# Optimization experiments

Hardware: AMD Instinct MI355X
Metric: run time of the kernel (lower is better)

Reference implementation:

```python
import jax, jax.numpy as jnp
from jax import lax

D_MODEL = 1024
BATCH = 1
SEQ = 16384
DEPTH = 4

GRID_W = 64
CTX_LEN = 256
N_MIXERS = 4
CTX_READERS = (0, 2)
N_PER_MIXER = tuple((DEPTH - k + N_MIXERS - 1) // N_MIXERS for k in range(N_MIXERS))
N_MOD = 9
D_FF = 2816
EPS = 1e-6
Q_BLOCK = 128
MLA_HEADS = 8
MLA_Q_LORA = 384
MLA_KV_LORA = 256
MLA_NOPE = 128
MLA_ROPE = 64
MLA_V = 128
MLA_SCALE = (MLA_NOPE + MLA_ROPE) ** -0.5
ROPE_BASE = 10000.0
ROPE_PAIRS_PER_AXIS = MLA_ROPE // 4
POOL_WINDOWS = (2, 4, 8, 16)
POOL_GROUPS = 4
POOL_GROUP = D_MODEL // POOL_GROUPS
NA_HEADS = 16
NA_HEAD_DIM = D_MODEL // NA_HEADS
NA_ROWS = 8
NA_COLS = 16
NA_SCALE = NA_HEAD_DIM ** -0.5
CONV_WIDTH = 3


def rms_norm(x):
    xf = x.astype(jnp.float32)
    return (xf * lax.rsqrt(jnp.mean(xf * xf, axis=-1, keepdims=True) + EPS)).astype(x.dtype)


def modulate(x, shift, scale):
    return rms_norm(x) * (1 + scale) + shift


def ada_params(cond, w, b):
    m = jax.nn.silu(cond) @ w + b
    return jnp.split(m[:, None, :], N_MOD, axis=-1)


def swiglu(h, w_in, w_out):
    g, u = jnp.split(h @ w_in, 2, axis=-1)
    return (jax.nn.silu(g) * u) @ w_out


def axial_rope_angles(T):
    t = jnp.arange(T)
    row = (t // GRID_W).astype(jnp.float32)
    col = (t % GRID_W).astype(jnp.float32)
    freqs = ROPE_BASE ** (-jnp.arange(ROPE_PAIRS_PER_AXIS, dtype=jnp.float32) / ROPE_PAIRS_PER_AXIS)
    return jnp.concatenate([row[:, None] * freqs, col[:, None] * freqs], axis=-1)


def rope_2d(x, ang):
    shape = (1, ang.shape[0]) + (1,) * (x.ndim - 3) + (ang.shape[1],)
    cos = jnp.cos(ang).reshape(shape)
    sin = jnp.sin(ang).reshape(shape)
    xp = x.astype(jnp.float32).reshape(x.shape[:-1] + (-1, 2))
    x0, x1 = xp[..., 0], xp[..., 1]
    out = jnp.stack([x0 * cos - x1 * sin, x0 * sin + x1 * cos], axis=-1)
    return out.reshape(x.shape).astype(x.dtype)


def mla_attention(qn, qr, kn, kr, v):
    B, T, H, _ = qn.shape
    blk = min(Q_BLOCK, T)
    nb = T // blk

    def to_blocks(a):
        return jnp.moveaxis(a.reshape((B, nb, blk) + a.shape[2:]), 1, 0)

    def one_block(qs):
        qn_b, qr_b = qs
        s = (jnp.einsum('bqhd,bkhd->bhqk', qn_b, kn) + jnp.einsum('bqhr,bkr->bhqk', qr_b, kr)) * MLA_SCALE
        p = jax.nn.softmax(s.astype(jnp.float32), axis=-1).astype(v.dtype)
        return jnp.einsum('bhqk,bkhd->bqhd', p, v)

    o = lax.map(one_block, (to_blocks(qn), to_blocks(qr)))
    return jnp.moveaxis(o, 0, 1).reshape(B, T, H * MLA_V)


def mla_mixer(hx, hc, ang, ctx_out, w_dq, g_dq, w_uq, w_dkv, g_dkv, w_uk, w_uv, g_qn, g_qr, g_kn, g_kr, w_o):
    def queries(h):
        cq = rms_norm(h @ w_dq) * g_dq
        q = jnp.einsum('btr,rhd->bthd', cq, w_uq)
        return rms_norm(q[..., :MLA_NOPE]) * g_qn, rms_norm(q[..., MLA_NOPE:]) * g_qr

    def keys_values(h):
        kv = h @ w_dkv
        ckv = rms_norm(kv[..., :MLA_KV_LORA]) * g_dkv
        kn = rms_norm(jnp.einsum('btr,rhd->bthd', ckv, w_uk)) * g_kn
        kr = rms_norm(kv[..., MLA_KV_LORA:]) * g_kr
        v = jnp.einsum('btr,rhd->bthd', ckv, w_uv)
        return kn, kr, v

    qn, qr = queries(hx)
    qr = rope_2d(qr, ang)
    kn, kr, v = keys_values(hx)
    kr = rope_2d(kr, ang)
    kn_c, kr_c, v_c = keys_values(hc)
    o = mla_attention(qn, qr,
                      jnp.concatenate([kn_c, kn], axis=1),
                      jnp.concatenate([kr_c, kr], axis=1),
                      jnp.concatenate([v_c, v], axis=1))
    yx = o @ w_o
    yc = None
    if ctx_out:
        qn_c, qr_c = queries(hc)
        yc = mla_attention(qn_c, qr_c, kn_c, kr_c, v_c) @ w_o
    return yx, yc


def pool_mixer(h, w_pool, scale):
    B, T, D = h.shape
    hg = h.reshape(B, T, POOL_GROUPS, POOL_GROUP)
    hf = hg.astype(jnp.float32)
    cs = jnp.concatenate([jnp.zeros((B, 1, POOL_GROUPS, POOL_GROUP), jnp.float32), jnp.cumsum(hf, axis=1)], axis=1)
    t = jnp.arange(T)[:, None]
    half = jnp.array(POOL_WINDOWS, dtype=jnp.int32)[None, :] // 2
    lo = jnp.clip(t - half, 0, T)
    hi = jnp.clip(t + half, 0, T)
    g_idx = jnp.arange(POOL_GROUPS)
    win_sum = cs[:, hi, g_idx] - cs[:, lo, g_idx]
    mean = win_sum / (hi - lo).astype(jnp.float32)[None, :, :, None]
    y = (mean - hf).astype(h.dtype)
    return jnp.einsum('btgc,gcd->btgd', y, w_pool).reshape(B, T, D) * scale


def dense_attention(q, k, v, scale):
    s = jnp.einsum('bqhd,bkhd->bhqk', q, k) * scale
    p = jax.nn.softmax(s.astype(jnp.float32), axis=-1).astype(v.dtype)
    return jnp.einsum('bhqk,bkhd->bqhd', p, v)


def na_mixer(hx, hc, ctx_out, w_qkv, g_q, g_k, rpb, w_o):
    B, S, D = hx.shape
    rows = S // GRID_W
    kr_win = min(NA_ROWS, rows)
    w = w_qkv.reshape(D, 3, NA_HEADS, NA_HEAD_DIM)
    pl = jnp.einsum('btd,dnhe->btnhe', hx, w)
    q = rms_norm(pl[:, :, 0]) * g_q
    k = rms_norm(pl[:, :, 1]) * g_k
    v = pl[:, :, 2]
    pc = jnp.einsum('btd,dnhe->btnhe', hc, w[:, 1:])
    k_c = rms_norm(pc[:, :, 0]) * g_k
    v_c = pc[:, :, 1]

    qg = q.reshape(B, rows, GRID_W, NA_HEADS, NA_HEAD_DIM)
    kg = k.reshape(B, rows, GRID_W, NA_HEADS, NA_HEAD_DIM)
    vg = v.reshape(B, rows, GRID_W, NA_HEADS, NA_HEAD_DIM)
    cols = jnp.arange(GRID_W)
    col_start = jnp.clip(cols - NA_COLS // 2, 0, GRID_W - NA_COLS)
    col_idx = col_start[:, None] + jnp.arange(NA_COLS)[None, :]
    dc_idx = col_idx - cols[:, None] + (NA_COLS - 1)
    n_loc = kr_win * NA_COLS

    def one_row(r):
        rs = jnp.clip(r - kr_win // 2, 0, rows - kr_win)
        q_r = lax.dynamic_index_in_dim(qg, r, axis=1, keepdims=False)
        k_sel = lax.dynamic_slice_in_dim(kg, rs, kr_win, axis=1)[:, :, col_idx]
        v_sel = lax.dynamic_slice_in_dim(vg, rs, kr_win, axis=1)[:, :, col_idx]
        dr_idx = rs + jnp.arange(kr_win) - r + (NA_ROWS - 1)
        bias = rpb[:, dr_idx[:, None, None], dc_idx[None, :, :]].transpose(0, 2, 1, 3)
        s_loc = jnp.einsum('bqhd,biqjhd->bhqij', q_r, k_sel) * NA_SCALE + bias
        s_ctx = jnp.einsum('bqhd,bkhd->bhqk', q_r, k_c) * NA_SCALE
        s = jnp.concatenate([s_loc.reshape(B, NA_HEADS, GRID_W, n_loc), s_ctx], axis=-1)
        p = jax.nn.softmax(s.astype(jnp.float32), axis=-1).astype(v.dtype)
        p_loc = p[..., :n_loc].reshape(B, NA_HEADS, GRID_W, kr_win, NA_COLS)
        return (jnp.einsum('bhqij,biqjhd->bqhd', p_loc, v_sel)
                + jnp.einsum('bhqk,bkhd->bqhd', p[..., n_loc:], v_c))

    o = lax.map(one_row, jnp.arange(rows))
    yx = jnp.moveaxis(o, 0, 1).reshape(B, S, D) @ w_o
    yc = None
    if ctx_out:
        q_c = rms_norm(jnp.einsum('btd,dhe->bthe', hc, w[:, 0])) * g_q
        yc = dense_attention(q_c, k_c, v_c, NA_SCALE).reshape(hc.shape) @ w_o
    return yx, yc


def conv_mixer(h, w_in, w_conv, w_out):
    b_gate, c_gate, u = jnp.split(h @ w_in, 3, axis=-1)
    z = lax.conv_general_dilated(c_gate * u, w_conv[:, None, :], window_strides=(1,),
                                 padding=((CONV_WIDTH // 2, CONV_WIDTH // 2),),
                                 dimension_numbers=('NWC', 'WIO', 'NWC'),
                                 feature_group_count=h.shape[-1])
    return (b_gate * z) @ w_out


def setup_inputs(seed: int = 0) -> dict:
    key = jax.random.key(seed)
    ks = iter(jax.random.split(key, 40))
    D = D_MODEL
    nA, nB, nC, nD = N_PER_MIXER

    def nrm(shape, scale):
        return scale * jax.random.normal(next(ks), shape, jnp.float32)

    def gain(shape):
        return 1.0 + 0.02 * jax.random.normal(next(ks), shape, jnp.float32)

    return {
        "x": nrm((BATCH, SEQ, D), 1.0),
        "c": nrm((BATCH, D), 1.0),
        "ctx": nrm((BATCH, CTX_LEN, D), 1.0),
        "c_ctx": nrm((D,), 1.0),
        "mod_w": nrm((DEPTH, D, N_MOD * D), 0.5 * D ** -0.5),
        "mod_b": nrm((DEPTH, N_MOD * D), 0.01),
        "ffn_w_in": nrm((DEPTH, 2, D, 2 * D_FF), D ** -0.5),
        "ffn_w_out": nrm((DEPTH, 2, D_FF, D), D_FF ** -0.5),
        "mla_w_dq": nrm((nA, D, MLA_Q_LORA), D ** -0.5),
        "mla_g_dq": gain((nA, MLA_Q_LORA)),
        "mla_w_uq": nrm((nA, MLA_Q_LORA, MLA_HEADS, MLA_NOPE + MLA_ROPE), MLA_Q_LORA ** -0.5),
        "mla_w_dkv": nrm((nA, D, MLA_KV_LORA + MLA_ROPE), D ** -0.5),
        "mla_g_dkv": gain((nA, MLA_KV_LORA)),
        "mla_w_uk": nrm((nA, MLA_KV_LORA, MLA_HEADS, MLA_NOPE), MLA_KV_LORA ** -0.5),
        "mla_w_uv": nrm((nA, MLA_KV_LORA, MLA_HEADS, MLA_V), MLA_KV_LORA ** -0.5),
        "mla_g_qn": gain((nA, MLA_NOPE)),
        "mla_g_qr": gain((nA, MLA_ROPE)),
        "mla_g_kn": gain((nA, MLA_NOPE)),
        "mla_g_kr": gain((nA, MLA_ROPE)),
        "mla_w_o": nrm((nA, MLA_HEADS * MLA_V, D), (MLA_HEADS * MLA_V) ** -0.5),
        "pool_w": nrm((nB, POOL_GROUPS, POOL_GROUP, POOL_GROUP), POOL_GROUP ** -0.5),
        "pool_scale": 1.0 + 0.1 * jax.random.normal(next(ks), (nB, D), jnp.float32),
        "na_w_qkv": nrm((nC, D, 3 * NA_HEADS * NA_HEAD_DIM), D ** -0.5),
        "na_g_q": gain((nC, NA_HEAD_DIM)),
        "na_g_k": gain((nC, NA_HEAD_DIM)),
        "na_rpb": nrm((nC, NA_HEADS, 2 * NA_ROWS - 1, 2 * NA_COLS - 1), 0.1),
        "na_w_o": nrm((nC, NA_HEADS * NA_HEAD_DIM, D), (NA_HEADS * NA_HEAD_DIM) ** -0.5),
        "conv_w_in": nrm((nD, D, 3 * D), D ** -0.5),
        "conv_w": nrm((nD, CONV_WIDTH, D), CONV_WIDTH ** -0.5),
        "conv_w_out": nrm((nD, D, D), D ** -0.5),
    }


def reference(x, c, ctx, c_ctx, mod_w, mod_b, ffn_w_in, ffn_w_out,
              mla_w_dq, mla_g_dq, mla_w_uq, mla_w_dkv, mla_g_dkv, mla_w_uk, mla_w_uv,
              mla_g_qn, mla_g_qr, mla_g_kn, mla_g_kr, mla_w_o,
              pool_w, pool_scale,
              na_w_qkv, na_g_q, na_g_k, na_rpb, na_w_o,
              conv_w_in, conv_w, conv_w_out):
    B, S, _ = x.shape
    ang = axial_rope_angles(S)
    h_ctx = ctx
    for i in range(DEPTH):
        kind = i % N_MIXERS
        j = i // N_MIXERS
        reads_ctx = kind in CTX_READERS
        ctx_after = any((l % N_MIXERS) in CTX_READERS for l in range(i + 1, DEPTH))
        ctx_live = reads_ctx or ctx_after
        mx = ada_params(c, mod_w[i], mod_b[i])
        x = x + 0.5 * mx[2] * swiglu(modulate(x, mx[0], mx[1]), ffn_w_in[i, 0], ffn_w_out[i, 0])
        hx = modulate(x, mx[3], mx[4])
        hc = None
        if ctx_live:
# ... rest of the reference not shown
```

## Files before the change

### kernel.hip

```cpp
#include <hip/hip_runtime.h>
#include <hip/hip_cooperative_groups.h>
#include <cstdio>
#include <cstdint>
namespace cg = cooperative_groups;
__device__ __forceinline__ int opaque_tid() { int t = (int)threadIdx.x; asm volatile("" : "+v"(t)); return t; }
#define LAS __attribute__((address_space(3)))
#define XB_TMO      128
#define XB_XCNT(j)  (256  + 64 * (j))
#define XB_XSUB(j)  (1280 + 64 * (j))
#define XB_XGEN(j)  (2304 + 64 * (j))
#define XB_TOP      3328
#define XB_TOPGEN   3392
#define XCD_BAR_WORDS 3456
#define XB_SPIN_CAP (1u << 18)

__device__ __forceinline__ unsigned xb_ld(unsigned* p)              { return __hip_atomic_load(p, __ATOMIC_RELAXED, __HIP_MEMORY_SCOPE_AGENT); }
__device__ __forceinline__ unsigned xb_add(unsigned* p, unsigned v) { return __hip_atomic_fetch_add(p, v, __ATOMIC_RELAXED, __HIP_MEMORY_SCOPE_AGENT); }
__device__ __forceinline__ unsigned xb_xcc_id() { return (unsigned)__builtin_amdgcn_s_getreg((3 << 11) | 20) & 0xFu; }
#define XB_SPIN(cond, bar) do { unsigned _sp = 0; while (cond) { __builtin_amdgcn_s_sleep(1); \
    if ((++_sp & 255u) == 0u) { if (xb_ld(&(bar)[XB_TMO])) break; if (_sp > XB_SPIN_CAP) { atomicAdd(&(bar)[XB_TMO], 1u); break; } } } } while (0)

struct XcdBarrier {
    unsigned* bar; unsigned x;
    volatile LAS unsigned* st;
// ... 218 lines not shown
    for (int o = 1; o < 64; o <<= 1) v += __shfl_xor(v, o);
    return v;
}
#define LDS_WAIT() asm volatile("s_waitcnt lgkmcnt(0)" ::: "memory")

constexpr size_t al256(size_t x) { return (x + 255) & ~(size_t)255; }
constexpr size_t WS_X = 0;
constexpr size_t WS_H = WS_X + al256((size_t)MT * D * 4);
constexpr size_t WS_BIG = WS_H + al256((size_t)MT * D * 2);
constexpr size_t WS_MIX = WS_BIG + al256((size_t)MT * 3072 * 2);
constexpr size_t WS_DQKV = WS_MIX + al256((size_t)MT * D * 2);
constexpr size_t WS_CQN = WS_DQKV + al256((size_t)MT * 768 * 2);
constexpr size_t WS_CKVN = WS_CQN + al256((size_t)MT * 384 * 2);
constexpr size_t WS_QF = WS_CKVN + al256((size_t)MT * 256 * 2);
constexpr size_t WS_KF = WS_QF + al256((size_t)8 * MT * 192 * 2);
constexpr size_t WS_VT = WS_KF + al256((size_t)8 * MT * 192 * 2);
constexpr size_t WS_MODP = WS_VT + al256((size_t)1024 * MT * 2);
constexpr size_t WS_MOD = WS_MODP + al256((size_t)4 * 32 * 2 * 9216 * 4);
constexpr size_t WS_WIN = WS_MOD + al256((size_t)4 * 2 * 9216 * 4);
constexpr size_t WS_WOUT = WS_WIN + al256((size_t)8 * 5632 * 1024 * 2);
constexpr size_t WS_MLA_DQKV = WS_WOUT + al256((size_t)8 * 1024 * 2816 * 2);
constexpr size_t WS_MLA_UQ = WS_MLA_DQKV + al256((size_t)768 * 1024 * 2);
constexpr size_t WS_MLA_UK = WS_MLA_UQ + al256((size_t)1536 * 384 * 2);
constexpr size_t WS_MLA_UVT = WS_MLA_UK + al256((size_t)1024 * 256 * 2);
constexpr size_t WS_MLA_O = WS_MLA_UVT + al256((size_t)1024 * 256 * 2);
constexpr size_t WS_POOL = WS_MLA_O + al256((size_t)1024 * 1024 * 2);
constexpr size_t WS_NA_QK = WS_POOL + al256((size_t)1024 * 1024 * 2);
constexpr size_t WS_NA_VT = WS_NA_QK + al256((size_t)2048 * 1024 * 2);
constexpr size_t WS_NA_O = WS_NA_VT + al256((size_t)1024 * 1024 * 2);
constexpr size_t WS_CV_IN = WS_NA_O + al256((size_t)1024 * 1024 * 2);
constexpr size_t WS_CV_OUT = WS_CV_IN + al256((size_t)3072 * 1024 * 2);
constexpr size_t WS_BAR = WS_CV_OUT + al256((size_t)1024 * 1024 * 2);
constexpr size_t WS_END = WS_BAR + al256((size_t)XCD_BAR_WORDS * 4);

struct EpiStore {
    static constexpr bool PERM = true, AFTER_DRAIN = false;
    bf16_t* O; int ldc; int row_base;
    __device__ __forceinline__ void operator()(const f32x4 (&acc)[2][2][4][2], const Unit& u, int wr, int wc, int fr, int fq) const {
        const int row0 = row_base + u.pm * 256 + wr * 64 + fr, col0 = u.pn * 256 + wc * 32 + 8 * fq;
#pragma unroll
        for (int ai = 0; ai < 2; ++ai)
#pragma unroll
            for (int m = 0; m < 4; ++m) { bf16_t* rowp = O + (size_t)(row0 + ai * 128 + m * 16) * ldc + col0;
#pragma unroll
                for (int bj = 0; bj < 2; ++bj) { const f32x4 v0 = acc[ai][bj][m][0], v1 = acc[ai][bj][m][1];
                    u32x4 w; w.x = pk2(v0[0], v0[1]); w.y = pk2(v0[2], v0[3]); w.z = pk2(v1[0], v1[1]); w.w = pk2(v1[2], v1[3]);
                    *(u32x4*)(rowp + bj * 128) = w; } }
    }
};
__device__ __forceinline__ float silu_f(float g) { return g * __builtin_amdgcn_rcpf(1.f + __expf(-g)); }
struct EpiSwiglu {
    static constexpr bool PERM = true, AFTER_DRAIN = false;
    bf16_t* O; int ldc; int row_base;
    __device__ __forceinline__ void operator()(const f32x4 (&acc)[2][2][4][2], const Unit& u, int wr, int wc, int fr, int fq) const {
        const int row0 = row_base + u.pm * 256 + wr * 64 + fr, col0 = u.pn * 128 + wc * 32 + 8 * fq;
#pragma unroll
        for (int ai = 0; ai < 2; ++ai)
#pragma unroll
            for (int m = 0; m < 4; ++m) { bf16_t* rowp = O + (size_t)(row0 + ai * 128 + m * 16) * ldc + col0;
                const f32x4 g0 = acc[ai][0][m][0], g1 = acc[ai][0][m][1], u0 = acc[ai][1][m][0], u1 = acc[ai][1][m][1];
                u32x4 w;
                w.x = pk2(silu_f(g0[0]) * u0[0], silu_f(g0[1]) * u0[1]); w.y = pk2(silu_f(g0[2]) * u0[2], silu_f(g0[3]) * u0[3]);
                w.z = pk2(silu_f(g1[0]) * u1[0], silu_f(g1[1]) * u1[1]); w.w = pk2(silu_f(g1[2]) * u1[2], silu_f(g1[3]) * u1[3]);
                *(u32x4*)rowp = w; }
    }
};
struct EpiResid {
    static constexpr bool PERM = true, AFTER_DRAIN = false;
    const float* xin; float* xout; const float* gate; float coef; int row_base; int out_row_off; int in_row_off;
    __device__ __forceinline__ void operator()(const f32x4 (&acc)[2][2][4][2], const Unit& u, int wr, int wc, int fr, int fq) const {
        const int row0 = row_base + u.pm * 256 + wr * 64 + fr, col0 = u.pn * 256 + wc * 32 + 8 * fq;
        f32x4 gv[2][2];
#pragma unroll
        for (int bj = 0; bj < 2; ++bj)
#pragma unroll
            for (int n = 0; n < 2; ++n) gv[bj][n] = *(const f32x4*)(gate + col0 + bj * 128 + 4 * n) * coef;
#pragma unroll
        for (int ai = 0; ai < 2; ++ai)
#pragma unroll
            for (int m = 0; m < 4; ++m) { const int row = row0 + ai * 128 + m * 16;
                const float* xi = xin + (size_t)(row - in_row_off) * D + col0; float* xo = xout + (size_t)(row - out_row_off) * D + col0;
#pragma unroll
                for (int bj = 0; bj < 2; ++bj)
#pragma unroll
                    for (int n = 0; n < 2; ++n) { const f32x4 xv = *(const f32x4*)(xi + bj * 128 + 4 * n);
                        *(f32x4*)(xo + bj * 128 + 4 * n) = xv + gv[bj][n] * acc[ai][bj][m][n]; } }
    }
};
struct EpiNaQK {
    static constexpr bool PERM = true, AFTER_DRAIN = false;
    bf16_t* QN; bf16_t* KN; const float* g_q; const float* g_k; float qscale;
    __device__ __forceinline__ void operator()(const f32x4 (&acc)[2][2][4][2], const Unit& u, int wr, int wc, int fr, int fq) const {
        const int hh = u.pn * 4 + wc; const bool isq = hh < 16; const int h = hh & 15;
        const float* g = isq ? g_q : g_k; const float sc = isq ? qscale : 1.f;
        bf16_t* outb = (isq ? QN : KN) + (size_t)h * MT * 64;
        f32x4 gv[2][2];
#pragma unroll
        for (int bj = 0; bj < 2; ++bj)
#pragma unroll
            for (int n = 0; n < 2; ++n) gv[bj][n] = *(const f32x4*)(g + 32 * bj + 8 * fq + 4 * n) * sc;
        const int row0 = u.pm * 256 + wr * 64 + fr;
#pragma unroll
        for (int ai = 0; ai < 2; ++ai)
#pragma unroll
            for (int m = 0; m < 4; ++m) { const int row = row0 + ai * 128 + m * 16;
                float ss = 0.f;
#pragma unroll
                for (int bj = 0; bj < 2; ++bj)
#pragma unroll
                    for (int n = 0; n < 2; ++n) { const f32x4 v = acc[ai][bj][m][n]; ss += (v[0] * v[0] + v[1] * v[1]) + (v[2] * v[2] + v[3] * v[3]); }
                ss += __shfl_xor(ss, 16); ss += __shfl_xor(ss, 32);
                const float rinv = rsqrtf(ss * (1.f / 64.f) + EPS);
#pragma unroll
                for (int bj = 0; bj < 2; ++bj) { const f32x4 v0 = acc[ai][bj][m][0] * gv[bj][0] * rinv, v1 = acc[ai][bj][m][1] * gv[bj][1] * rinv;
                    u32x4 w; w.x = pk2(v0[0], v0[1]); w.y = pk2(v0[2], v0[3]); w.z = pk2(v1[0], v1[1]); w.w = pk2(v1[2], v1[3]);
                    *(u32x4*)(outb + (size_t)row * 64 + 32 * bj + 8 * fq) = w; } }
    }
};
struct EpiMulPair {
    static constexpr bool PERM = true, AFTER_DRAIN = false;
    bf16_t* O; int ldc; int row_base;
    __device__ __forceinline__ void operator()(const f32x4 (&acc)[2][2][4][2], const Unit& u, int wr, int wc, int fr, int fq) const {
        const int row0 = row_base + u.pm * 256 + wr * 64 + fr, col0 = u.pn * 128 + wc * 32 + 8 * fq;
#pragma unroll
        for (int ai = 0; ai < 2; ++ai)
#pragma unroll
            for (int m = 0; m < 4; ++m) { bf16_t* rowp = O + (size_t)(row0 + ai * 128 + m * 16) * ldc + col0;
                const f32x4 p0 = acc[ai][0][m][0] * acc[ai][1][m][0], p1 = acc[ai][0][m][1] * acc[ai][1][m][1];
                u32x4 w; w.x = pk2(p0[0], p0[1]); w.y = pk2(p0[2], p0[3]); w.z = pk2(p1[0], p1[1]); w.w = pk2(p1[2], p1[3]);
                *(u32x4*)rowp = w; }
    }
};
template <class Epi>
__device__ __forceinline__ void run_gemm(LAS unsigned char* lds, const bf16_t* A, const bf16_t* Bt, int M, int N, int K, const Epi& E, int rot) {
    pg8::Gemm g{A, Bt, M, N, K}; pg8::StaticOrder S; S.init(M, N, (int)gridDim.x, (int)((blockIdx.x + (unsigned)rot) % gridDim.x));
    pg8::gemm_phase<Epi, pg8::StaticOrder, true, true>(lds, g, S, E);
}

template <int K>
__device__ __forceinline__ void ctx_resid(LAS unsigned char* lds, const bf16_t* __restrict__ A, const bf16_t* __restrict__ Bt, const float* Xin, float* X,
                                          const float* __restrict__ gate, float coef) {
    const int tid = opaque_tid(), wave = tid >> 6, lane = tid & 63, fr = lane & 15, fq = lane >> 4;
    LAS float* part = (LAS float*)lds;
    constexpr int kw = K / 8;
    for (int p = blockIdx.x; p < 256; p += gridDim.x) {
        const int rb = p >> 4, cb = p & 15;
        f32x4 acc[4];
#pragma unroll
        for (int j = 0; j < 4; ++j) acc[j] = (f32x4){0.f, 0.f, 0.f, 0.f};
        const bf16_t* ap = A + (size_t)(16 * rb + fr) * K + wave * kw + 8 * fq;
        const bf16_t* bp = Bt + (size_t)(64 * cb + fr) * K + wave * kw + 8 * fq;
        const int erow = tid >> 5, ecol = (tid & 31) * 2; const size_t xo = (size_t)(16 * rb + erow) * D + 64 * cb + ecol;
        f32v2 xv = *(const f32v2*)(Xin + xo); const f32v2 gvv = *(const f32v2*)(gate + 64 * cb + ecol);
#pragma unroll
        for (int k = 0; k < kw; k += 32) {
            const bf16x8 a = *(const bf16x8*)(ap + k);
#pragma unroll
            for (int j = 0; j < 4; ++j) { const bf16x8 b = *(const bf16x8*)(bp + (size_t)(16 * j) * K + k); acc[j] = __builtin_amdgcn_mfma_f32_16x16x32_bf16(b, a, acc[j], 0, 0, 0); }
        }
#pragma unroll
        for (int j = 0; j < 4; ++j) *(LAS f32x4*)(part + (wave * 16 + fr) * 64 + 16 * j + 4 * fq) = acc[j];
        __syncthreads();
        { float s0 = 0.f, s1 = 0.f;
#pragma unroll
            for (int w = 0; w < 8; ++w) { const f32v2 v = *(const LAS f32v2*)(part + (w * 16 + erow) * 64 + ecol); s0 += v.x; s1 += v.y; }
            xv.x += coef * gvv.x * s0; xv.y += coef * gvv.y * s1; *(f32v2*)(X + xo) = xv; }
        __syncthreads();
    }
}

__device__ __forceinline__ void ctx_resid_pool(LAS unsigned char* lds, const bf16_t* __restrict__ Yg, const bf16_t* __restrict__ Wg, float* X, const float* __restrict__ gate) {
    const int tid = opaque_tid(), wave = tid >> 6, lane = tid & 63, fr = lane & 15, fq = lane >> 4;
    LAS float* part = (LAS float*)lds;
    for (int p = blockIdx.x; p < 256; p += gridDim.x) {
        const int g = p >> 6, rb = (p >> 2) & 15, cb = p & 3;
        const int erow = tid >> 5, ecol = (tid & 31) * 2; const size_t xo = (size_t)(16 * rb + erow) * D + 256 * g + 64 * cb + ecol;
        f32v2 xv = *(const f32v2*)(X + xo); const f32v2 gvv = *(const f32v2*)(gate + 256 * g + 64 * cb + ecol);
        const bf16x8 a = *(const bf16x8*)(Yg + ((size_t)g * MT + 16 * rb + fr) * 256 + 32 * wave + 8 * fq);
        f32x4 acc[4];
#pragma unroll
        for (int j = 0; j < 4; ++j) { const bf16x8 b = *(const bf16x8*)(Wg + ((size_t)g * 256 + 64 * cb + 16 * j + fr) * 256 + 32 * wave + 8 * fq);
            acc[j] = __builtin_amdgcn_mfma_f32_16x16x32_bf16(b, a, (f32x4){0.f, 0.f, 0.f, 0.f}, 0, 0, 0); }
#pragma unroll
        for (int j = 0; j < 4; ++j) *(LAS f32x4*)(part + (wave * 16 + fr) * 64 + 16 * j + 4 * fq) = acc[j];
        __syncthreads();
        { float s0 = 0.f, s1 = 0.f;
#pragma unroll
            for (int w = 0; w < 8; ++w) { const f32v2 v = *(const LAS f32v2*)(part + (w * 16 + erow) * 64 + ecol); s0 += v.x; s1 += v.y; }
            xv.x += gvv.x * s0; xv.y += gvv.y * s1; *(f32v2*)(X + xo) = xv; }
        __syncthreads();
    }
}

__device__ __forceinline__ void tr_item(const float* __restrict__ W, int ldw, int k0, int sc0, bf16_t* __restrict__ WT, int ldt, int dr0, int dc0,
                                        const float* __restrict__ scale, LAS float* scr, int lane) {
#pragma unroll 16
    for (int i = 0; i < 32; ++i) { const int kk = 2 * i + (lane >> 5); scr[kk * 33 + (lane & 31)] = W[(size_t)(k0 + kk) * ldw + sc0 + (lane & 31)]; }
    LDS_WAIT();
    const int c = lane & 7;
#pragma unroll
    for (int j = 0; j < 4; ++j) { const int n = (lane >> 3) + 8 * j; const LAS float* s = scr + (8 * c) * 33 + n;
        const float sc = scale ? scale[dr0 + n] : 1.f;
        u32x4 o; o.x = pk2(s[0 * 33] * sc, s[1 * 33] * sc); o.y = pk2(s[2 * 33] * sc, s[3 * 33] * sc); o.z = pk2(s[4 * 33] * sc, s[5 * 33] * sc); o.w = pk2(s[6 * 33] * sc, s[7 * 33] * sc);
        *(u32x4*)(WT + (size_t)(dr0 + n) * ldt + dc0 + k0 + 8 * c) = o; }
    LDS_WAIT();
}
struct ConvCtx { long base; int gw, ngw, lane; LAS float* scr; };
__device__ __forceinline__ void conv_job(ConvCtx& c, const float* W, int ldw, int K, int sc0, int ncols, bf16_t* WT, int ldt, int dr0, int dc0, const float* scale, int mode) {
    const int nblk = ncols / 32; const long n_items = (long)(K / 64) * nblk;
    long rem = ((long)c.gw - c.base) % c.ngw; if (rem < 0) rem += c.ngw;
    for (long g = c.base + rem; g < c.base + n_items; g += c.ngw) {
        const int it = (int)(g - c.base), kb = it / nblk, nb = it % nblk, n0 = 32 * nb;
        int src_col = sc0 + n0;
        if (mode == 1) { const int pn = n0 >> 8, bj = (n0 >> 7) & 1, j0 = n0 & 127; src_col = bj * DFF + 128 * pn + j0; }
        if (mode == 3) { const int pn = n0 >> 8, bj = (n0 >> 7) & 1, j0 = n0 & 127; src_col = sc0 + bj * 1024 + 128 * pn + j0; }
        if (mode == 2) { const int pn = n0 >> 8, bj = (n0 >> 7) & 1, wcc = (n0 >> 5) & 3; src_col = sc0 + (pn * 4 + wcc) * 64 + 32 * bj; }
        tr_item(W, ldw, 64 * kb, src_col, WT, ldt, dr0 + n0, dc0, scale, c.scr, c.lane);
    }
    c.base += n_items;
}

__device__ __forceinline__ void norm_phase(const float* __restrict__ Xc, const float* __restrict__ Xl, bf16_t* __restrict__ H, const float* __restrict__ modL, int i_shift, int i_scale, int row_begin) {
    const int tid_ = opaque_tid(), lane = tid_ & 63, gw = blockIdx.x * NWAVE + (tid_ >> 6), ngw = gridDim.x * NWAVE;
    for (int row = row_begin + gw; row < MT; row += ngw) {
        const float* mp = modL + (row >= CTX ? 9216 : 0);
        const f32x4* xr = (const f32x4*)(row >= CTX ? Xl + (size_t)(row - CTX) * D : Xc + (size_t)row * D) + lane;
        f32x4 v[4]; float ss = 0.f;
#pragma unroll
        for (int j = 0; j < 4; ++j) { v[j] = xr[64 * j]; ss += (v[j].x * v[j].x + v[j].y * v[j].y) + (v[j].z * v[j].z + v[j].w * v[j].w); }
        const float rinv = rsqrtf(wave_sum(ss) * (1.f / D) + EPS);
        u32x2* o = (u32x2*)(H + (size_t)row * D) + lane;
#pragma unroll
        for (int j = 0; j < 4; ++j) {
            const f32x4 sh = *((const f32x4*)(mp + i_shift * D) + lane + 64 * j), sc = *((const f32x4*)(mp + i_scale * D) + lane + 64 * j);
            const f32x4 h = v[j] * rinv * (sc + 1.f) + sh;
            u32x2 w; w.x = pk2(h.x, h.y); w.y = pk2(h.z, h.w); o[64 * j] = w; }
    }
}

__device__ __forceinline__ float rope_elem(float val, float oth, int e, int t) {
    if (t < 0) return val;
    const int p = e >> 1, fi = p & 15;
    const float freq = __builtin_amdgcn_exp2f(-(float)fi * (13.287712379549449f / 16.f));
    const float pos = (p < 16) ? (float)(t >> 6) : (float)(t & 63);
    const float rev = pos * freq * 0.15915494309189535f, fr_ = rev - floorf(rev);
    const float sn = __builtin_amdgcn_sinf(fr_), cs = __builtin_amdgcn_cosf(fr_);
    return (e & 1) ? (oth * sn + val * cs) : (val * cs - oth * sn);
}

__device__ __forceinline__ void mla_na_phase(const bf16_t* __restrict__ R, bf16_t* __restrict__ CQN, bf16_t* __restrict__ CKVN, bf16_t* __restrict__ KF,
                                             const float* __restrict__ g_dq, const float* __restrict__ g_dkv, const float* __restrict__ g_kr) {
    const int tid_ = opaque_tid(), lane = tid_ & 63, gw = blockIdx.x * NWAVE + (tid_ >> 6), ngw = gridDim.x * NWAVE;
    for (int rowa = gw; rowa < MT; rowa += 2 * ngw) {
        int rows[2] = {rowa, min(rowa + ngw, MT - 1)};
        unsigned q[2][3]; u32x2 kv[2]; float kr[2], ss[2], sk[2], sr[2];
#pragma unroll
        for (int u = 0; u < 2; ++u) { const bf16_t* r = R + (size_t)rows[u] * 768;
#pragma unroll
            for (int j = 0; j < 3; ++j) q[u][j] = *((const unsigned*)r + lane + 64 * j);
            kv[u] = *((const u32x2*)(r + 384) + lane); kr[u] = bf1(r[640 + lane]); }
#pragma unroll
        for (int u = 0; u < 2; ++u) { float s_ = 0.f;
#pragma unroll
            for (int j = 0; j < 3; ++j) { const float a = bf_lo(q[u][j]), b = bf_hi(q[u][j]); s_ += a * a + b * b; }
            ss[u] = s_;
            const float k0 = bf_lo(kv[u].x), k1 = bf_hi(kv[u].x), k2 = bf_lo(kv[u].y), k3 = bf_hi(kv[u].y);
            sk[u] = k0 * k0 + k1 * k1 + k2 * k2 + k3 * k3; sr[u] = kr[u] * kr[u]; }
#pragma unroll
        for (int o = 1; o < 64; o <<= 1)
#pragma unroll
            for (int u = 0; u < 2; ++u) { ss[u] += __shfl_xor(ss[u], o); sk[u] += __shfl_xor(sk[u], o); sr[u] += __shfl_xor(sr[u], o); }
#pragma unroll
        for (int u = 0; u < 2; ++u) { const int row = rows[u];
            const float rq = rsqrtf(ss[u] * (1.f / 384.f) + EPS), rk = rsqrtf(sk[u] * (1.f / 256.f) + EPS), rr = rsqrtf(sr[u] * (1.f / 64.f) + EPS);
#pragma unroll
            for (int j = 0; j < 3; ++j) { const int e = 2 * lane + 128 * j;
                *((unsigned*)(CQN + (size_t)row * 384) + lane + 64 * j) = pk2(bf_lo(q[u][j]) * rq * g_dq[e], bf_hi(q[u][j]) * rq * g_dq[e + 1]); }
            const float k0 = bf_lo(kv[u].x), k1 = bf_hi(kv[u].x), k2 = bf_lo(kv[u].y), k3 = bf_hi(kv[u].y);
            u32x2 w; w.x = pk2(k0 * rk * g_dkv[4 * lane], k1 * rk * g_dkv[4 * lane + 1]); w.y = pk2(k2 * rk * g_dkv[4 * lane + 2], k3 * rk * g_dkv[4 * lane + 3]);
            *((u32x2*)(CKVN + (size_t)row * 256) + lane) = w;
            const float val = kr[u] * rr * g_kr[lane], oth = __shfl_xor(val, 1);
            const bf16_t ko = f2bf(rope_elem(val, oth, lane, row - CTX));
#pragma unroll
            for (int h = 0; h < 8; ++h) KF[((size_t)h * MT + row) * 192 + 128 + lane] = ko; }
    }
}
__device__ __forceinline__ void mla_nb_phase(const bf16_t* __restrict__ QR, const bf16_t* __restrict__ KR, bf16_t* __restrict__ QF, bf16_t* __restrict__ KF,
                                             const float* __restrict__ g_qn, const float* __restrict__ g_qr, const float* __restrict__ g_kn, float qscale) {
    const int tid_ = opaque_tid(), lane = tid_ & 63, gw = blockIdx.x * NWAVE + (tid_ >> 6), ngw = gridDim.x * NWAVE;
    const float gq0 = g_qn[2 * lane], gq1 = g_qn[2 * lane + 1], gk0 = g_kn[2 * lane], gk1 = g_kn[2 * lane + 1], gr = g_qr[lane];
    for (int row = gw; row < MT; row += ngw) {
#pragma unroll 4
        for (int h = 0; h < 8; ++h) {
            const bf16_t* q = QR + (size_t)row * 1536 + h * 192;
            const unsigned qn = *((const unsigned*)q + lane); const float qrv = bf1(q[128 + lane]);
            const unsigned kn = *((const unsigned*)(KR + (size_t)row * 1024 + h * 128) + lane);
            const float a = bf_lo(qn), b = bf_hi(qn), c = bf_lo(kn), d = bf_hi(kn);
            const float r1 = rsqrtf(wave_sum(a * a + b * b) * (1.f / 128.f) + EPS);
            const float r2 = rsqrtf(wave_sum(qrv * qrv) * (1.f / 64.f) + EPS);
            const float r3 = rsqrtf(wave_sum(c * c + d * d) * (1.f / 128.f) + EPS);
            bf16_t* qo = QF + ((size_t)h * MT + row) * 192;
            *((unsigned*)qo + lane) = pk2(a * r1 * gq0 * qscale, b * r1 * gq1 * qscale);
            const float val = qrv * r2 * gr, oth = __shfl_xor(val, 1);
            qo[128 + lane] = f2bf(rope_elem(val, oth, lane, row - CTX) * qscale);
            *((unsigned*)(KF + ((size_t)h * MT + row) * 192) + lane) = pk2(c * r3 * gk0, d * r3 * gk1);
        }
    }
}
__device__ __forceinline__ void na_norm_phase(const bf16_t* __restrict__ R, bf16_t* __restrict__ QN, bf16_t* __restrict__ KN,
                                              const float* __restrict__ g_q, const float* __restrict__ g_k, float qscale) {
    const int tid_ = opaque_tid(), lane = tid_ & 63, gw = blockIdx.x * NWAVE + (tid_ >> 6), ngw = gridDim.x * NWAVE;
    const int e0 = 8 * (lane & 7);
    for (int row = gw; row < MT; row += ngw) {
#pragma unroll
        for (int j = 0; j < 4; ++j) {
            const u32x4 v = *((const u32x4*)(R + (size_t)row * 2048 + j * 512) + lane);
            float f[8] = {bf_lo(v.x), bf_hi(v.x), bf_lo(v.y), bf_hi(v.y), bf_lo(v.z), bf_hi(v.z), bf_lo(v.w), bf_hi(v.w)};
            float ss = 0.f;
#pragma unroll
            for (int i = 0; i < 8; ++i) ss += f[i] * f[i];
            ss += __shfl_xor(ss, 1); ss += __shfl_xor(ss, 2); ss += __shfl_xor(ss, 4);
            const float rinv = rsqrtf(ss * (1.f / 64.f) + EPS);
            const int seg = j * 8 + (lane >> 3);
            const bool isq = seg < 16; const int h = seg & 15;
            const float* g = isq ? g_q : g_k; const float sc = isq ? rinv * qscale : rinv;
            u32x4 w; w.x = pk2(f[0] * sc * g[e0], f[1] * sc * g[e0 + 1]); w.y = pk2(f[2] * sc * g[e0 + 2], f[3] * sc * g[e0 + 3]);
            w.z = pk2(f[4] * sc * g[e0 + 4], f[5] * sc * g[e0 + 5]); w.w = pk2(f[6] * sc * g[e0 + 6], f[7] * sc * g[e0 + 7]);
            *(u32x4*)((isq ? QN : KN) + ((size_t)h * MT + row) * 64 + e0) = w;
        }
    }
}
template <int G>
__device__ __forceinline__ void pool_group(const bf16_t* __restrict__ H, bf16_t* __restrict__ Y) {
    constexpr int HALF = 1 << G, W = 2 * HALF;
    const long n = (long)MT * 32, stride = (long)gridDim.x * NTHR;
    for (long idx = (long)blockIdx.x * NTHR + opaque_tid(); idx < n; idx += stride) {
        const int row = (int)(idx >> 5), ch = G * 32 + (int)(idx & 31);
        const int base = row >= CTX ? CTX : 0, T = row >= CTX ? SEQ : CTX, ts = row - base;
        const int lo = max(ts - HALF, 0), hi = min(ts + HALF, T);
        u32x4 v[W];
#pragma unroll
        for (int j = 0; j < W; ++j) { const int r = min(max(ts - HALF + j, 0), T - 1); v[j] = *((const u32x4*)(H + (size_t)(base + r) * D) + ch); }
        const u32x4 c = *((const u32x4*)(H + (size_t)row * D) + ch);
        float s[8] = {0, 0, 0, 0, 0, 0, 0, 0};
#pragma unroll
        for (int j = 0; j < W; ++j) { const int r = ts - HALF + j; const float wgt = (r >= lo && r < hi) ? 1.f : 0.f;
            s[0] += wgt * bf_lo(v[j].x); s[1] += wgt * bf_hi(v[j].x); s[2] += wgt * bf_lo(v[j].y); s[3] += wgt * bf_hi(v[j].y);
            s[4] += wgt * bf_lo(v[j].z); s[5] += wgt * bf_hi(v[j].z); s[6] += wgt * bf_lo(v[j].w); s[7] += wgt * bf_hi(v[j].w); }
        const float inv = 1.f / (float)(hi - lo);
        u32x4 w; w.x = pk2(s[0] * inv - bf_lo(c.x), s[1] * inv - bf_hi(c.x)); w.y = pk2(s[2] * inv - bf_lo(c.y), s[3] * inv - bf_hi(c.y));
        w.z = pk2(s[4] * inv - bf_lo(c.z), s[5] * inv - bf_hi(c.z)); w.w = pk2(s[6] * inv - bf_lo(c.w), s[7] * inv - bf_hi(c.w));
        *((u32x4*)(Y + ((size_t)G * MT + row) * 256) + (int)(idx & 31)) = w;
    }
}
__device__ __forceinline__ void pool_phase(const bf16_t* __restrict__ H, bf16_t* __restrict__ Y) {
    pool_group<0>(H, Y); pool_group<1>(H, Y); pool_group<2>(H, Y); pool_group<3>(H, Y);
}
__device__ __forceinline__ void conv_phase(const bf16_t* __restrict__ CU, const bf16_t* __restrict__ Bg, bf16_t* __restrict__ G, const float* __restrict__ cw) {
    const long n = (long)MT * 128, stride = (long)gridDim.x * NTHR;
    for (long idx = (long)CTX * 128 + (long)blockIdx.x * NTHR + opaque_tid(); idx < n; idx += stride) {
        const int row = (int)(idx >> 7), ch = (int)(idx & 127);
        float z[8] = {0, 0, 0, 0, 0, 0, 0, 0};
#pragma unroll
        for (int k = 0; k < 3; ++k) { const int r = row + k - 1;
            if (r >= CTX && r < MT) {
                const u32x4 c = *((const u32x4*)(CU + (size_t)r * D) + ch);
                const f32x4 w0 = *((const f32x4*)(cw + k * D) + 2 * ch), w1 = *((const f32x4*)(cw + k * D) + 2 * ch + 1);
                z[0] += w0.x * bf_lo(c.x); z[1] += w0.y * bf_hi(c.x); z[2] += w0.z * bf_lo(c.y); z[3] += w0.w * bf_hi(c.y);
                z[4] += w1.x * bf_lo(c.z); z[5] += w1.y * bf_hi(c.z); z[6] += w1.z * bf_lo(c.w); z[7] += w1.w * bf_hi(c.w); } }
        const u32x4 b = *((const u32x4*)(Bg + (size_t)row * D) + ch);
        u32x4 w; w.x = pk2(z[0] * bf_lo(b.x), z[1] * bf_hi(b.x)); w.y = pk2(z[2] * bf_lo(b.y), z[3] * bf_hi(b.y));
        w.z = pk2(z[4] * bf_lo(b.z), z[5] * bf_hi(b.z)); w.w = pk2(z[6] * bf_lo(b.w), z[7] * bf_hi(b.w));
        *((u32x4*)(G + (size_t)row * D) + ch) = w;
    }
}

template <int DQK, int DV, bool NA>
__device__ __forceinline__ void attn_phase(LAS unsigned char* lds, const bf16_t* __restrict__ Q, const bf16_t* __restrict__ Kf, const bf16_t* __restrict__ VT,
                                           bf16_t* __restrict__ O, const float* __restrict__ rpb, int H, bool with_ctx) {
    constexpr int KSTR = (DQK + 8) * 2, VSTR = (64 + 8) * 2, KBUF = 64 * KSTR, VBUF = DV * VSTR;
    constexpr int KCH = DQK / 8, NKL = 64 * KCH / NTHR, NVL = DV * 8 / NTHR, NKS = DQK / 16, NDV = DV / 32;
    constexpr int RPB_OFF = 2 * KBUF + 2 * VBUF;
    const int tid = opaque_tid(), wave = tid >> 6, lane = tid & 63, r = lane & 31, hh = lane >> 5;
    LAS float* rpbL = (LAS float*)(lds + RPB_OFF);
    const int nbig = 64 * H, nunits = with_ctx ? 65 * H : 64 * H;
    for (int u = blockIdx.x; u < nunits; u += gridDim.x) {
        int head, qb;
        if (u < nbig) { const int b = u & 255, rnd = u >> 8, xcd = b & 7, slot = b >> 3; head = xcd + 8 * (rnd >> 1); qb = 1 + (rnd & 1) * 32 + slot; }
        else { head = u - nbig; qb = 0; }
        int nloc = 0, rlo = 0, NT;
        if (!NA) NT = (qb == 0) ? 4 : 260;
        else { if (qb > 0) { const int r0 = 4 * (qb - 1); rlo = min(max(r0 - 4, 0), 248); const int rhi = min(max(r0 - 1, 0), 248) + 7; nloc = rhi - rlo + 1; } NT = nloc + 4; }
#define TILE_ROW0(t) (!NA ? 64 * (t) : ((t) < nloc ? CTX + 64 * (rlo + (t)) : 64 * ((t) - nloc)))
        const int qrow = 256 * qb + 32 * wave + r;
        const int rq = 4 * (qb - 1) + (wave >> 1), cq = 32 * (wave & 1) + r;
        const int rs = min(max(rq - 4, 0), 248), cs = min(max(cq - 8, 0), 48);
        bf16x8 qf[NKS];
#pragma unroll
        for (int ks = 0; ks < NKS; ++ks) qf[ks] = *(const bf16x8*)(Q + ((size_t)head * MT + qrow) * DQK + 16 * ks + 8 * hh);
        u32x4 kreg[NKL], vreg[NVL];
#define ATT_LOAD(t) do { const int row0_ = TILE_ROW0(t); \
        _Pragma("unroll") for (int i = 0; i < NKL; ++i) { const int c_ = tid + NTHR * i, kr_ = c_ / KCH, kc_ = c_ % KCH; kreg[i] = *(const u32x4*)(Kf + ((size_t)head * MT + row0_ + kr_) * DQK + kc_ * 8); } \
        _Pragma("unroll") for (int i = 0; i < NVL; ++i) { const int c_ = tid + NTHR * i, vr_ = c_ >> 3, vc_ = c_ & 7; vreg[i] = *(const u32x4*)(VT + (size_t)(head * DV + vr_) * MT + row0_ + vc_ * 8); } } while (0)
#define ATT_STORE(buf) do { \
        _Pragma("unroll") for (int i = 0; i < NKL; ++i) { const int c_ = tid + NTHR * i, kr_ = c_ / KCH, kc_ = c_ % KCH; *(LAS u32x4*)(lds + (buf) * KBUF + kr_ * KSTR + kc_ * 16) = kreg[i]; } \
        _Pragma("unroll") for (int i = 0; i < NVL; ++i) { const int c_ = tid + NTHR * i, vr_ = c_ >> 3, vc_ = c_ & 7; *(LAS u32x4*)(lds + 2 * KBUF + (buf) * VBUF + vr_ * VSTR + vc_ * 16) = vreg[i]; } } while (0)
        ATT_LOAD(0); ATT_STORE(0);
        if (NA) { for (int i = tid; i < 15 * 31; i += NTHR) rpbL[i] = rpb[head * (15 * 31) + i] * LOG2E; }
        __syncthreads();
        float mrun = -INFINITY, lsum = 0.f;
        f32x16 o[NDV];
#pragma unroll
        for (int d = 0; d < NDV; ++d)
#pragma unroll
            for (int i = 0; i < 16; ++i) o[d][i] = 0.f;
        for (int t = 0; t < NT; ++t) {
            const int cur = t & 1;
            if (t + 1 < NT) ATT_LOAD(t + 1);
            bool active = true; int rr = 0; const bool local = NA && (t < nloc);
            if (local) { rr = rlo + t; active = (rr >= rs) && (rr < rs + 8); }
            if (active) {
                f32x16 s[2];
#pragma unroll
                for (int kb = 0; kb < 2; ++kb) {
#pragma unroll
                    for (int i = 0; i < 16; ++i) s[kb][i] = 0.f;
#pragma unroll
                    for (int ks = 0; ks < NKS; ++ks) {
                        const bf16x8 a = *(const LAS bf16x8*)(lds + cur * KBUF + (32 * kb + r) * KSTR + (16 * ks + 8 * hh) * 2);
                        s[kb] = __builtin_amdgcn_mfma_f32_32x32x16_bf16(a, qf[ks], s[kb], 0, 0, 0);
                    }
                }
                if (local) {
                    const int dr = rr - rq + 7;
#pragma unroll
                    for (int kb = 0; kb < 2; ++kb)
#pragma unroll
                        for (int i = 0; i < 16; ++i) { const int kc = 32 * kb + (i & 3) + 8 * (i >> 2) + 4 * hh; const bool valid = (kc >= cs) && (kc < cs + 16);
                            const int dc = min(max(kc - cq + 15, 0), 30);
                            const float bias = rpbL[dr * 31 + dc];
                            s[kb][i] = valid ? s[kb][i] + bias : -INFINITY; }
                }
                float mx = s[0][0];
#pragma unroll
                for (int i = 1; i < 16; ++i) mx = fmaxf(mx, s[0][i]);
#pragma unroll
                for (int i = 0; i < 16; ++i) mx = fmaxf(mx, s[1][i]);
                mx = fmaxf(mx, __shfl_xor(mx, 32));
                const float mnew = fmaxf(mrun, mx), alpha = __builtin_amdgcn_exp2f(mrun - mnew);
                mrun = mnew;
                float ps = 0.f;
#pragma unroll
                for (int kb = 0; kb < 2; ++kb)
#pragma unroll
                    for (int i = 0; i < 16; ++i) { s[kb][i] = __builtin_amdgcn_exp2f(s[kb][i] - mnew); ps += s[kb][i]; }
                lsum = lsum * alpha + ps;
#pragma unroll
                for (int d = 0; d < NDV; ++d)
#pragma unroll
                    for (int i = 0; i < 16; ++i) o[d][i] *= alpha;
#pragma unroll
                for (int kb = 0; kb < 2; ++kb)
#pragma unroll
                    for (int sx = 0; sx < 2; ++sx) {
                        u32x4 pw; pw.x = pk2(s[kb][8 * sx + 0], s[kb][8 * sx + 1]); pw.y = pk2(s[kb][8 * sx + 2], s[kb][8 * sx + 3]);
                        pw.z = pk2(s[kb][8 * sx + 4], s[kb][8 * sx + 5]); pw.w = pk2(s[kb][8 * sx + 6], s[kb][8 * sx + 7]);
                        const bf16x8 pb = __builtin_bit_cast(bf16x8, pw);
#pragma unroll
                        for (int d = 0; d < NDV; ++d) {
                            const LAS unsigned char* vp = lds + 2 * KBUF + cur * VBUF + (32 * d + r) * VSTR + (32 * kb + 16 * sx + 4 * hh) * 2;
                            const u32x2 v0 = *(const LAS u32x2*)vp, v1 = *(const LAS u32x2*)(vp + 16);
                            u32x4 vw; vw.x = v0.x; vw.y = v0.y; vw.z = v1.x; vw.w = v1.y;
                            o[d] = __builtin_amdgcn_mfma_f32_32x32x16_bf16(__builtin_bit_cast(bf16x8, vw), pb, o[d], 0, 0, 0);
                        }
                    }
            }
            if (t + 1 < NT) ATT_STORE(cur ^ 1);
            __syncthreads();
        }
        const float ltot = lsum + __shfl_xor(lsum, 32), inv = 1.f / ltot;
        bf16_t* orow = O + (size_t)qrow * (H * DV) + head * DV;
#pragma unroll
        for (int d = 0; d < NDV; ++d)
#pragma unroll
            for (int g = 0; g < 4; ++g) { u32x2 w; w.x = pk2(o[d][4 * g] * inv, o[d][4 * g + 1] * inv); w.y = pk2(o[d][4 * g + 2] * inv, o[d][4 * g + 3] * inv);
                *(u32x2*)(orow + 32 * d + 8 * g + 4 * hh) = w; }
#undef ATT_LOAD
#undef ATT_STORE
#undef TILE_ROW0
    }
}

__device__ __forceinline__ void attn_na16_phase(LAS unsigned char* lds, const bf16_t* __restrict__ Q, const bf16_t* __restrict__ Kf, const bf16_t* __restrict__ VT, bf16_t* __restrict__ O,
                                                const float* __restrict__ rpb) {
    constexpr int H = 16, HD = 64, KSTR = 144, VSTR = 144, KBUF = 64 * KSTR, VBUF = 64 * VSTR, RPB_OFF = 2 * KBUF + 2 * VBUF;
    const int tid = opaque_tid(), wave = tid >> 6, lane = tid & 63, r = lane & 31, hh = lane >> 5;
    LAS float* rpbL = (LAS float*)(lds + RPB_OFF);
    const int cg_ = wave & 3, rp = wave >> 2, kc0 = min(max(16 * cg_ - 8, 0), 32);
    for (int u = blockIdx.x; u < 64 * H; u += gridDim.x) {
        const int b = u & 255, rnd = u >> 8, xcd = b & 7, slot = b >> 3, head = xcd + 8 * (rnd >> 1), qb = (rnd & 1) * 32 + slot;
        const int r0 = 4 * qb, rlo = min(max(r0 - 4, 0), 248), rhi = min(max(r0 - 1, 0), 248) + 7, nloc = rhi - rlo + 1, NT = nloc + 4;
        const int rq = r0 + 2 * rp + (r >> 4), cq = 16 * cg_ + (r & 15);
        const int rs = min(max(rq - 4, 0), 248), cs = min(max(cq - 8, 0), 48);
        const int wlo = min(max(r0 + 2 * rp - 4, 0), 248), whi = min(max(r0 + 2 * rp - 3, 0), 248) + 7;
        const int qrow = CTX + 64 * rq + cq;
        unsigned vmask = 0u;
#pragma unroll
        for (int i = 0; i < 16; ++i) { const int kc_ = kc0 + (i & 3) + 8 * (i >> 2) + 4 * hh; if (kc_ >= cs && kc_ < cs + 16) vmask |= 1u << i; }
        const int dcb = kc0 + 4 * hh - cq + 15;
        bf16x8 qf[4];
#pragma unroll
        for (int ks = 0; ks < 4; ++ks) qf[ks] = *(const bf16x8*)(Q + ((size_t)head * MT + qrow) * HD + 16 * ks + 8 * hh);
        u32x4 kreg, vreg;
#define NA_ROW0(t) ((t) < nloc ? CTX + 64 * (rlo + (t)) : 64 * ((t) - nloc))
#define NA_LOAD(t) do { const int row0_ = NA_ROW0(t); kreg = *(const u32x4*)(Kf + ((size_t)head * MT + row0_ + (tid >> 3)) * HD + (tid & 7) * 8); \
        vreg = *(const u32x4*)(VT + (size_t)(head * HD + (tid >> 3)) * MT + row0_ + (tid & 7) * 8); } while (0)
#define NA_STORE(buf) do { *(LAS u32x4*)(lds + (buf) * KBUF + (tid >> 3) * KSTR + (tid & 7) * 16) = kreg; *(LAS u32x4*)(lds + 2 * KBUF + (buf) * VBUF + (tid >> 3) * VSTR + (tid & 7) * 16) = vreg; } while (0)
        __syncthreads();
        NA_LOAD(0); NA_STORE(0);
        for (int i = tid; i < 15 * 31; i += NTHR) rpbL[64 + i] = rpb[head * (15 * 31) + i] * LOG2E;
        __syncthreads();
        float mrun = -INFINITY, lsum = 0.f;
        f32x16 o[2];
// ... 320 lines not shown
```

Before: 4.770 ms.

## Batch global loads ahead of compute in several memory-bound phases

Restructures four device phases (ctx residual GEMM, norm, MLA q/k norm, short conv) so every global load is issued up front, with sched_barrier fences that stop the compiler interleaving them with compute. The goal is more memory-level parallelism and less load latency exposed per iteration. The MLA norm also batches the eight per-head wave reductions into one interleaved shuffle loop instead of serial wave_sum calls. The conv replaces its bounds branch with clamped loads and a multiplicative mask. These changes raise register pressure and could lower occupancy.

```diff
diff --git a/kernel.hip b/kernel.hip
--- a/kernel.hip
+++ b/kernel.hip
@@ -394,11 +394,20 @@
         const bf16_t* bp = Bt + (size_t)(64 * cb + fr) * K + wave * kw + 8 * fq;
         const int erow = tid >> 5, ecol = (tid & 31) * 2; const size_t xo = (size_t)(16 * rb + erow) * D + 64 * cb + ecol;
         f32v2 xv = *(const f32v2*)(Xin + xo); const f32v2 gvv = *(const f32v2*)(gate + 64 * cb + ecol);
-#pragma unroll
-        for (int k = 0; k < kw; k += 32) {
-            const bf16x8 a = *(const bf16x8*)(ap + k);
-#pragma unroll
-            for (int j = 0; j < 4; ++j) { const bf16x8 b = *(const bf16x8*)(bp + (size_t)(16 * j) * K + k); acc[j] = __builtin_amdgcn_mfma_f32_16x16x32_bf16(b, a, acc[j], 0, 0, 0); }
+        constexpr int NS = kw / 32;
+#pragma unroll
+        for (int k0 = 0; k0 < NS; k0 += 4) {
+            bf16x8 av[4], bv[4][4];
+#pragma unroll
+            for (int s2 = 0; s2 < 4; ++s2) if (k0 + s2 < NS) { av[s2] = *(const bf16x8*)(ap + 32 * (k0 + s2));
+#pragma unroll
+                for (int j = 0; j < 4; ++j) bv[s2][j] = *(const bf16x8*)(bp + (size_t)(16 * j) * K + 32 * (k0 + s2)); }
+            __builtin_amdgcn_sched_barrier(0);
+#pragma unroll
+            for (int s2 = 0; s2 < 4; ++s2) if (k0 + s2 < NS) {
+#pragma unroll
+                for (int j = 0; j < 4; ++j) acc[j] = __builtin_amdgcn_mfma_f32_16x16x32_bf16(bv[s2][j], av[s2], acc[j], 0, 0, 0); }
+            __builtin_amdgcn_sched_barrier(0);
         }
 #pragma unroll
         for (int j = 0; j < 4; ++j) *(LAS f32x4*)(part + (wave * 16 + fr) * 64 + 16 * j + 4 * fq) = acc[j];
@@ -467,15 +476,18 @@
     for (int row = row_begin + gw; row < MT; row += ngw) {
         const float* mp = modL + (row >= CTX ? 9216 : 0);
         const f32x4* xr = (const f32x4*)(row >= CTX ? Xl + (size_t)(row - CTX) * D : Xc + (size_t)row * D) + lane;
-        f32x4 v[4]; float ss = 0.f;
-#pragma unroll
-        for (int j = 0; j < 4; ++j) { v[j] = xr[64 * j]; ss += (v[j].x * v[j].x + v[j].y * v[j].y) + (v[j].z * v[j].z + v[j].w * v[j].w); }
+        f32x4 v[4], sh[4], sc[4];
+#pragma unroll
+        for (int j = 0; j < 4; ++j) { v[j] = xr[64 * j]; sh[j] = *((const f32x4*)(mp + i_shift * D) + lane + 64 * j); sc[j] = *((const f32x4*)(mp + i_scale * D) + lane + 64 * j); }
+        __builtin_amdgcn_sched_barrier(0);
+        float ss = 0.f;
+#pragma unroll
+        for (int j = 0; j < 4; ++j) ss += (v[j].x * v[j].x + v[j].y * v[j].y) + (v[j].z * v[j].z + v[j].w * v[j].w);
         const float rinv = rsqrtf(wave_sum(ss) * (1.f / D) + EPS);
         u32x2* o = (u32x2*)(H + (size_t)row * D) + lane;
 #pragma unroll
         for (int j = 0; j < 4; ++j) {
-            const f32x4 sh = *((const f32x4*)(mp + i_shift * D) + lane + 64 * j), sc = *((const f32x4*)(mp + i_scale * D) + lane + 64 * j);
-            const f32x4 h = v[j] * rinv * (sc + 1.f) + sh;
+            const f32x4 h = v[j] * rinv * (sc[j] + 1.f) + sh[j];
             u32x2 w; w.x = pk2(h.x, h.y); w.y = pk2(h.z, h.w); o[64 * j] = w; }
     }
 }
@@ -532,20 +544,25 @@
     const int tid_ = opaque_tid(), lane = tid_ & 63, gw = blockIdx.x * NWAVE + (tid_ >> 6), ngw = gridDim.x * NWAVE;
     const float gq0 = g_qn[2 * lane], gq1 = g_qn[2 * lane + 1], gk0 = g_kn[2 * lane], gk1 = g_kn[2 * lane + 1], gr = g_qr[lane];
     for (int row = gw; row < MT; row += ngw) {
-#pragma unroll 4
+        unsigned qn[8], kn[8]; float qrv[8], s1[8], s2[8], s3[8];
+#pragma unroll
+        for (int h = 0; h < 8; ++h) { const bf16_t* q = QR + (size_t)row * 1536 + h * 192;
+            qn[h] = *((const unsigned*)q + lane); qrv[h] = bf1(q[128 + lane]); kn[h] = *((const unsigned*)(KR + (size_t)row * 1024 + h * 128) + lane); }
+        __builtin_amdgcn_sched_barrier(0);
+#pragma unroll
+        for (int h = 0; h < 8; ++h) { const float a = bf_lo(qn[h]), b2 = bf_hi(qn[h]), c = bf_lo(kn[h]), d = bf_hi(kn[h]); s1[h] = a * a + b2 * b2; s2[h] = qrv[h] * qrv[h]; s3[h] = c * c + d * d; }
+#pragma unroll
+        for (int o = 1; o < 64; o <<= 1)
+#pragma unroll
+            for (int h = 0; h < 8; ++h) { s1[h] += __shfl_xor(s1[h], o); s2[h] += __shfl_xor(s2[h], o); s3[h] += __shfl_xor(s3[h], o); }
+#pragma unroll
         for (int h = 0; h < 8; ++h) {
-            const bf16_t* q = QR + (size_t)row * 1536 + h * 192;
-            const unsigned qn = *((const unsigned*)q + lane); const float qrv = bf1(q[128 + lane]);
-            const unsigned kn = *((const unsigned*)(KR + (size_t)row * 1024 + h * 128) + lane);
-            const float a = bf_lo(qn), b = bf_hi(qn), c = bf_lo(kn), d = bf_hi(kn);
-            const float r1 = rsqrtf(wave_sum(a * a + b * b) * (1.f / 128.f) + EPS);
-            const float r2 = rsqrtf(wave_sum(qrv * qrv) * (1.f / 64.f) + EPS);
-            const float r3 = rsqrtf(wave_sum(c * c + d * d) * (1.f / 128.f) + EPS);
+            const float r1 = rsqrtf(s1[h] * (1.f / 128.f) + EPS), r2 = rsqrtf(s2[h] * (1.f / 64.f) + EPS), r3 = rsqrtf(s3[h] * (1.f / 128.f) + EPS);
             bf16_t* qo = QF + ((size_t)h * MT + row) * 192;
-            *((unsigned*)qo + lane) = pk2(a * r1 * gq0 * qscale, b * r1 * gq1 * qscale);
-            const float val = qrv * r2 * gr, oth = __shfl_xor(val, 1);
+            *((unsigned*)qo + lane) = pk2(bf_lo(qn[h]) * r1 * gq0 * qscale, bf_hi(qn[h]) * r1 * gq1 * qscale);
+            const float val = qrv[h] * r2 * gr, oth = __shfl_xor(val, 1);
             qo[128 + lane] = f2bf(rope_elem(val, oth, lane, row - CTX) * qscale);
-            *((unsigned*)(KF + ((size_t)h * MT + row) * 192) + lane) = pk2(c * r3 * gk0, d * r3 * gk1);
+            *((unsigned*)(KF + ((size_t)h * MT + row) * 192) + lane) = pk2(bf_lo(kn[h]) * r3 * gk0, bf_hi(kn[h]) * r3 * gk1);
         }
     }
 }
@@ -603,14 +620,16 @@
     for (long idx = (long)CTX * 128 + (long)blockIdx.x * NTHR + opaque_tid(); idx < n; idx += stride) {
         const int row = (int)(idx >> 7), ch = (int)(idx & 127);
         float z[8] = {0, 0, 0, 0, 0, 0, 0, 0};
-#pragma unroll
-        for (int k = 0; k < 3; ++k) { const int r = row + k - 1;
-            if (r >= CTX && r < MT) {
-                const u32x4 c = *((const u32x4*)(CU + (size_t)r * D) + ch);
-                const f32x4 w0 = *((const f32x4*)(cw + k * D) + 2 * ch), w1 = *((const f32x4*)(cw + k * D) + 2 * ch + 1);
-                z[0] += w0.x * bf_lo(c.x); z[1] += w0.y * bf_hi(c.x); z[2] += w0.z * bf_lo(c.y); z[3] += w0.w * bf_hi(c.y);
-                z[4] += w1.x * bf_lo(c.z); z[5] += w1.y * bf_hi(c.z); z[6] += w1.z * bf_lo(c.w); z[7] += w1.w * bf_hi(c.w); } }
+        u32x4 cv[3]; f32x4 w0v[3], w1v[3];
+#pragma unroll
+        for (int k = 0; k < 3; ++k) { const int r = min(max(row + k - 1, CTX), MT - 1);
+            cv[k] = *((const u32x4*)(CU + (size_t)r * D) + ch); w0v[k] = *((const f32x4*)(cw + k * D) + 2 * ch); w1v[k] = *((const f32x4*)(cw + k * D) + 2 * ch + 1); }
         const u32x4 b = *((const u32x4*)(Bg + (size_t)row * D) + ch);
+        __builtin_amdgcn_sched_barrier(0);
+#pragma unroll
+        for (int k = 0; k < 3; ++k) { const int r = row + k - 1; const float m = (r >= CTX && r < MT) ? 1.f : 0.f; const u32x4 c = cv[k]; const f32x4 w0 = w0v[k] * m, w1 = w1v[k] * m;
+            z[0] += w0.x * bf_lo(c.x); z[1] += w0.y * bf_hi(c.x); z[2] += w0.z * bf_lo(c.y); z[3] += w0.w * bf_hi(c.y);
+            z[4] += w1.x * bf_lo(c.z); z[5] += w1.y * bf_hi(c.z); z[6] += w1.z * bf_lo(c.w); z[7] += w1.w * bf_hi(c.w); }
         u32x4 w; w.x = pk2(z[0] * bf_lo(b.x), z[1] * bf_hi(b.x)); w.y = pk2(z[2] * bf_lo(b.y), z[3] * bf_hi(b.y));
         w.z = pk2(z[4] * bf_lo(b.z), z[5] * bf_hi(b.z)); w.w = pk2(z[6] * bf_lo(b.w), z[7] * bf_hi(b.w));
         *((u32x4*)(G + (size_t)row * D) + ch) = w;
```

After: 4.774 ms, median of 2. Within noise of the previous version (+0.1%).
